# Kernel tuning notes

Measured on AMD Instinct MI355X. Metric: run time of the kernel, lower is better.

## Reference

```python
import jax, jax.numpy as jnp
from jax import lax
import numpy as np

D_MODEL = 1024
BATCH = 4
SEQ = 8192
DEPTH = 1

EPS = 1e-6
D_FF = 2816
Q_BLOCK = 128
NEG = -1e30
FORCE_SCORE = 1e4
NSA_HEADS = 8
NSA_KV_GROUPS = 2
NSA_HPG = NSA_HEADS // NSA_KV_GROUPS
NSA_DK = 64
NSA_DV = 64
CMP_LEN = 32
CMP_STRIDE = 16
CMP_HID = 256
SEL_LEN = 64
SEL_TOPK = 16
WINDOW = 512
MLA_HEADS = 8
MLA_NOPE = 64
MLA_ROPE = 32
MLA_V = 64
MLA_Q_RANK = 256
MLA_KV_RANK = 128
ROPE_THETA = 10000.0
IN_SIZES = (NSA_HEADS * NSA_DK, 6 * NSA_KV_GROUPS * NSA_DK, 3 * NSA_HEADS, MLA_Q_RANK, MLA_KV_RANK, MLA_ROPE, 2 * D_MODEL)
D_IN = sum(IN_SIZES)


def rms_norm(x, g):
    xf = x.astype(jnp.float32)
    y = xf * lax.rsqrt(jnp.mean(xf * xf, axis=-1, keepdims=True) + EPS)
    return (y * g.astype(jnp.float32)).astype(x.dtype)


def swiglu(x, w_gate, w_up, w_down):
    return (jax.nn.silu(x @ w_gate) * (x @ w_up)) @ w_down


def masked_softmax(s, mask):
    s = jnp.where(mask, s, NEG)
    m = jnp.max(s, axis=-1, keepdims=True)
    e = jnp.exp(s - m) * mask
    return e / jnp.maximum(jnp.sum(e, axis=-1, keepdims=True), 1e-30)


def alibi_slopes(n):
    return (2.0 ** (-8.0 * np.arange(1, n + 1, dtype=np.float32) / n)).astype(np.float32)


def apply_rope(x, pos):
    half = x.shape[-1] // 2
    freqs = jnp.asarray(ROPE_THETA ** (-np.arange(half, dtype=np.float32) / half), jnp.float32)
    ang = pos.astype(jnp.float32)[:, None] * freqs[None, :]
    cos = jnp.cos(ang)[None, :, None, :]
    sin = jnp.sin(ang)[None, :, None, :]
    xf = x.astype(jnp.float32)
    x1, x2 = xf[..., :half], xf[..., half:]
    return jnp.concatenate([x1 * cos - x2 * sin, x1 * sin + x2 * cos], axis=-1).astype(x.dtype)


def nsa_compress(kv, pos_emb, w1, w2):
    b, s, g, d = kv.shape
    n_c = (s - CMP_LEN) // CMP_STRIDE + 1
    idx = np.arange(n_c)[:, None] * CMP_STRIDE + np.arange(CMP_LEN)[None, :]
    blocks = kv[:, idx] + pos_emb[None, None, :, None, :]
    blocks = blocks.transpose(0, 1, 3, 2, 4).reshape(b, n_c, g, CMP_LEN * d)
    return jax.nn.gelu(blocks @ w1) @ w2


def nsa_attention(q, k_cmp, v_cmp, k_slc, v_slc, k_win, v_win, branch_gates,
                  cmp_pos_k, cmp_w1_k, cmp_w2_k, cmp_pos_v, cmp_w1_v, cmp_w2_v):
    b, s, h, d = q.shape
    g, hg = NSA_KV_GROUPS, NSA_HPG
    n_c = (s - CMP_LEN) // CMP_STRIDE + 1
    n_sel = s // SEL_LEN
    top_k = min(SEL_TOPK, n_sel)
    n_tok = top_k * SEL_LEN
    kc = nsa_compress(k_cmp, cmp_pos_k, cmp_w1_k, cmp_w2_k)
    vc = nsa_compress(v_cmp, cmp_pos_v, cmp_w1_v, cmp_w2_v)
    cmp_end = jnp.asarray(np.arange(n_c) * CMP_STRIDE + CMP_LEN - 1, jnp.int32)
    c0 = np.arange(n_c) * CMP_STRIDE
    s0 = np.arange(n_sel) * SEL_LEN
    overlap = np.clip(np.minimum(c0[:, None] + CMP_LEN, s0[None, :] + SEL_LEN)
                      - np.maximum(c0[:, None], s0[None, :]), 0, None)
    overlap = jnp.asarray(overlap / CMP_LEN, jnp.float32)
    ks_blocks = k_slc.reshape(b, n_sel, SEL_LEN, g, d).transpose(0, 3, 1, 2, 4)
    vs_blocks = v_slc.reshape(b, n_sel, SEL_LEN, g, NSA_DV).transpose(0, 3, 1, 2, 4)
    kw = jnp.pad(k_win, ((0, 0), (WINDOW, 0), (0, 0), (0, 0)))
    vw = jnp.pad(v_win, ((0, 0), (WINDOW, 0), (0, 0), (0, 0)))
    qg = (q * NSA_DK ** -0.5).reshape(b, s, g, hg, d)
    gates = jax.nn.sigmoid(branch_gates.astype(jnp.float32)).reshape(b, s, g, hg, 3)
    slopes = jnp.asarray(alibi_slopes(h)).reshape(g, hg)[None, :, :, None, None]
    gather_blocks = jax.vmap(jax.vmap(lambda blk, ix: blk[ix]))
    sel_offsets = jnp.arange(SEL_LEN)
    blk_ids = jnp.arange(n_sel)
    win_offsets = jnp.arange(Q_BLOCK + WINDOW) - WINDOW

    def one_block(qi):
        q0 = qi * Q_BLOCK
        t = q0 + jnp.arange(Q_BLOCK)
        qb = lax.dynamic_slice_in_dim(qg, q0, Q_BLOCK, axis=1)
        gb = lax.dynamic_slice_in_dim(gates, q0, Q_BLOCK, axis=1)
        dist_c = t[:, None] - cmp_end[None, :]
        s_c = jnp.einsum('btghd,bigd->bghti', qb, kc).astype(jnp.float32) - slopes * dist_c.astype(jnp.float32)
        p_c = masked_softmax(s_c, dist_c >= 0)
        o_c = jnp.einsum('bghti,bigd->btghd', p_c.astype(vc.dtype), vc)
        imp = jnp.einsum('bghti,ij->bgtj', p_c, overlap)
        cur = (t // SEL_LEN)[:, None]
        forced = (blk_ids[None, :] == 0) | (blk_ids[None, :] == cur) | (blk_ids[None, :] == cur - 1)
        imp = jnp.where(blk_ids[None, :] <= cur, jnp.where(forced, FORCE_SCORE, imp), NEG)
        _, sel = lax.top_k(imp, top_k)
        ksel = gather_blocks(ks_blocks, sel).reshape(b, g, Q_BLOCK, n_tok, d)
        vsel = gather_blocks(vs_blocks, sel).reshape(b, g, Q_BLOCK, n_tok, NSA_DV)
        pos_s = (sel[..., None] * SEL_LEN + sel_offsets).reshape(b, g, Q_BLOCK, n_tok)
        dist_s = (t[None, None, :, None] - pos_s)[:, :, None]
        s_s = jnp.einsum('btghd,bgtnd->bghtn', qb, ksel).astype(jnp.float32) - slopes * dist_s.astype(jnp.float32)
        p_s = masked_softmax(s_s, dist_s >= 0)
        o_s = jnp.einsum('bghtn,bgtnd->btghd', p_s.astype(vsel.dtype), vsel)
        kwb = lax.dynamic_slice_in_dim(kw, q0, Q_BLOCK + WINDOW, axis=1)
        vwb = lax.dynamic_slice_in_dim(vw, q0, Q_BLOCK + WINDOW, axis=1)
        pos_w = q0 + win_offsets
        dist_w = t[:, None] - pos_w[None, :]
        mask_w = (dist_w >= 0) & (dist_w < WINDOW) & (pos_w[None, :] >= 0)
        s_w = jnp.einsum('btghd,bsgd->bghts', qb, kwb).astype(jnp.float32) - slopes * dist_w.astype(jnp.float32)
        p_w = masked_softmax(s_w, mask_w)
        o_w = jnp.einsum('bghts,bsgd->btghd', p_w.astype(vwb.dtype), vwb)
        o = gb[..., 0:1] * o_c + gb[..., 1:2] * o_s + gb[..., 2:3] * o_w
        return o.astype(q.dtype).reshape(b, Q_BLOCK, h * NSA_DV)

    out = lax.map(one_block, jnp.arange(s // Q_BLOCK))
    return out.transpose(1, 0, 2, 3).reshape(b, s, h * NSA_DV)


def mla_attention(c_q, c_kv, k_pe, q_norm_g, w_uq, kv_norm_g, w_ukv):
    b, s, _ = c_q.shape
    h = MLA_HEADS
    pos = jnp.arange(s)
    q = (rms_norm(c_q, q_norm_g) @ w_uq).reshape(b, s, h, MLA_NOPE + MLA_ROPE)
    kv = (rms_norm(c_kv, kv_norm_g) @ w_ukv).reshape(b, s, h, MLA_NOPE + MLA_V)
    q_pe = apply_rope(q[..., MLA_NOPE:], pos)
    k_rot = apply_rope(k_pe[:, :, None, :], pos)
    qf = jnp.concatenate([q[..., :MLA_NOPE], q_pe], axis=-1) * (MLA_NOPE + MLA_ROPE) ** -0.5
    k = jnp.concatenate([kv[..., :MLA_NOPE], jnp.broadcast_to(k_rot, (b, s, h, MLA_ROPE))], axis=-1)
    v = kv[..., MLA_NOPE:]

    def one_block(qi):
        q0 = qi * Q_BLOCK
        t = q0 + jnp.arange(Q_BLOCK)
        qb = lax.dynamic_slice_in_dim(qf, q0, Q_BLOCK, axis=1)
        sc = jnp.einsum('bthd,bshd->bhts', qb, k).astype(jnp.float32)
        sc = jnp.where(pos[None, :] <= t[:, None], sc, NEG)
        p = jax.nn.softmax(sc, axis=-1)
        o = jnp.einsum('bhts,bshd->bthd', p.astype(v.dtype), v)
        return o.reshape(b, Q_BLOCK, h * MLA_V)

    out = lax.map(one_block, jnp.arange(s // Q_BLOCK))
    return out.transpose(1, 0, 2, 3).reshape(b, s, h * MLA_V)


def setup_inputs(seed: int = 0) -> dict:
    key = jax.random.key(seed)
    ks = jax.random.split(key, 32)

    def dense(k, shape, fan_in):
        return jax.random.normal(k, shape, jnp.float32) * fan_in ** -0.5

    def gain(k, n):
        return 1.0 + 0.05 * jax.random.normal(k, (n,), jnp.float32)

    d_nsa = NSA_HEADS * NSA_DV
    d_mla = MLA_HEADS * MLA_V
    return {
        'x': jax.random.normal(ks[0], (BATCH, SEQ, D_MODEL), jnp.float32),
        'ff1_pre_g': gain(ks[1], D_MODEL),
        'ff1_post_g': gain(ks[2], D_MODEL),
        'ff1_w_gate': dense(ks[3], (D_MODEL, D_FF), D_MODEL),
        'ff1_w_up': dense(ks[4], (D_MODEL, D_FF), D_MODEL),
        'ff1_w_down': dense(ks[5], (D_FF, D_MODEL), D_FF),
        'mix_pre_g': gain(ks[6], D_MODEL),
        'mix_post_g': gain(ks[7], D_MODEL),
        'w_in': dense(ks[8], (D_MODEL, D_IN), D_MODEL),
        'cmp_pos_k': 0.1 * jax.random.normal(ks[9], (CMP_LEN, NSA_DK), jnp.float32),
        'cmp_w1_k': dense(ks[10], (CMP_LEN * NSA_DK, CMP_HID), CMP_LEN * NSA_DK),
        'cmp_w2_k': dense(ks[11], (CMP_HID, NSA_DK), CMP_HID),
        'cmp_pos_v': 0.1 * jax.random.normal(ks[12], (CMP_LEN, NSA_DV), jnp.float32),
        'cmp_w1_v': dense(ks[13], (CMP_LEN * NSA_DV, CMP_HID), CMP_LEN * NSA_DV),
        'cmp_w2_v': dense(ks[14], (CMP_HID, NSA_DV), CMP_HID),
        'mla_q_norm_g': gain(ks[15], MLA_Q_RANK),
        'mla_w_uq': dense(ks[16], (MLA_Q_RANK, MLA_HEADS * (MLA_NOPE + MLA_ROPE)), MLA_Q_RANK),
        'mla_kv_norm_g': gain(ks[17], MLA_KV_RANK),
        'mla_w_ukv': dense(ks[18], (MLA_KV_RANK, MLA_HEADS * (MLA_NOPE + MLA_V)), MLA_KV_RANK),
        'w_proj_nsa': dense(ks[19], (d_nsa, D_MODEL), d_nsa),
        'w_proj_mla': dense(ks[20], (d_mla, D_MODEL), d_mla),
        'w_out': dense(ks[21], (D_MODEL, D_MODEL), D_MODEL),
        'ff2_pre_g': gain(ks[22], D_MODEL),
        'ff2_post_g': gain(ks[23], D_MODEL),
        'ff2_w_gate': dense(ks[24], (D_MODEL, D_FF), D_MODEL),
        'ff2_w_up': dense(ks[25], (D_MODEL, D_FF), D_MODEL),
        'ff2_w_down': dense(ks[26], (D_FF, D_MODEL), D_FF),
    }


def reference(x, ff1_pre_g, ff1_post_g, ff1_w_gate, ff1_w_up, ff1_w_down, mix_pre_g, mix_post_g, w_in,
              cmp_pos_k, cmp_w1_k, cmp_w2_k, cmp_pos_v, cmp_w1_v, cmp_w2_v,
              mla_q_norm_g, mla_w_uq, mla_kv_norm_g, mla_w_ukv, w_proj_nsa, w_proj_mla, w_out,
              ff2_pre_g, ff2_post_g, ff2_w_gate, ff2_w_up, ff2_w_down):
    b, s, _ = x.shape
    split_at = [int(v) for v in np.cumsum(IN_SIZES)[:-1]]
    for _layer in range(DEPTH):
        x = x + 0.5 * rms_norm(swiglu(rms_norm(x, ff1_pre_g), ff1_w_gate, ff1_w_up, ff1_w_down), ff1_post_g)
        hmix = rms_norm(x, mix_pre_g)
        z = hmix @ w_in
        q_nsa, kv_nsa, g_nsa, c_q, c_kv, k_pe, g_merge = jnp.split(z, split_at, axis=-1)
        q_nsa = q_nsa.reshape(b, s, NSA_HEADS, NSA_DK)
        kv_nsa = kv_nsa.reshape(b, s, 6, NSA_KV_GROUPS, NSA_DK)
        g_nsa = g_nsa.reshape(b, s, NSA_HEADS, 3)
        y_nsa = nsa_attention(q_nsa, kv_nsa[:, :, 0], kv_nsa[:, :, 1], kv_nsa[:, :, 2], kv_nsa[:, :, 3],
                              kv_nsa[:, :, 4], kv_nsa[:, :, 5], g_nsa,
# ... rest of the reference not shown
```

## Files before the change

kernel.hip:

```cpp
#include <hip/hip_runtime.h>
#include <hip/hip_cooperative_groups.h>
#include <cstdio>
#include <cstdint>
namespace cg = cooperative_groups;
namespace pg8 {
#define PG8_LAS __attribute__((address_space(3)))
typedef unsigned short bf16_t;
typedef short bf16x8 __attribute__((ext_vector_type(8)));
typedef float f32x4 __attribute__((ext_vector_type(4)));
typedef unsigned u32x4 __attribute__((ext_vector_type(4)));
constexpr int BM = 256, BK = 64, HALF = 128, HTB = HALF * BK * 2  , STAGE_BYTES = 8 * HTB, NXCD = 8, WGM = 8;

__host__ __device__ __forceinline__ int lds_byte(int r, int c) { const int st = (r >> 4) * 2 + (c >> 5), rr = r & 15, cc = c & 31, ob = rr * 64 + cc * 2; return st * 1024 + (ob ^ (((ob >> 9) & 1) << 5)); }
__host__ __device__ __forceinline__ void stage_rc(int b, int& R, int& C) { const int st = b / 1024, sb = b % 1024, swz = sb ^ (((sb >> 9) & 1) << 5); R = (st >> 1) * 16 + swz / 64; C = (st & 1) * 32 + (swz % 64) / 2; }
__host__ __device__ __forceinline__ int perm32(int rho) { const int n = rho >> 4, i = rho & 15; return 8 * (i >> 2) + 4 * n + (i & 3); }

struct Unit { int pm, pn; };
struct Gemm { const bf16_t* A; const bf16_t* Bt; int M, N, K; };

struct StaticOrder {
    int nM, nN, nwg, G, c;
    __host__ __device__ void init(int M, int N, int G_, int c_) { nM = M / BM; nN = N / BM; nwg = nM * nN; G = G_; c = c_; }
    __host__ __device__ bool next(int i, Unit& u) const {
        const long L = (long)i * G + c; if (L >= nwg) return false;
// ... 64 lines not shown
        const char* nA = has_next ? (const char*)g.A + (size_t)nxt.pm * tstep : cA; const char* nB = has_next ? (const char*)g.Bt + (size_t)nxt.pn * tstep : cB;
        for (int t = 0; t < nt; t += 2) {
            const bool last = (t == nt - 2);
            const char* a1 = cA + (size_t)(t + 1) * kstep;
            const char* a2 = last ? nA : cA + (size_t)(t + 2) * kstep; const char* b2 = last ? nB : cB + (size_t)(t + 2) * kstep;
            const char* a3 = a2 + kstep; const char* b3 = b2 + kstep;
            if (last && has_next) S.a_ready(nxt);
            if constexpr (SP2) {
            PG8_LDB(B0, 0, 0); PG8_LDB(B1, 0, 1); PG8_SCHED; PG8_LDA(At, 0, 0); PG8_STAGE(PG8_SA(1, 1), a1 + hstep, voffA);
            PG8_WAIT_V(8); PG8_WAIT_L(0); PG8_BAR; PG8_MMA(0, 0, At, B0); PG8_MMA(0, 1, At, B1); PG8_BAR; PG8_SCHED;
            PG8_LDA(At, 0, 1); PG8_STAGE(PG8_SB(0, 0), b2, voffB); PG8_STAGE(PG8_SB(0, 1), b2 + hstep, voffB); PG8_STAGE(PG8_SA(0, 0), a2, voffA);
            PG8_WAIT_V(8); PG8_WAIT_L(0); PG8_BAR; PG8_MMA(1, 0, At, B0); PG8_MMA(1, 1, At, B1); PG8_BAR; PG8_SCHED;
            PG8_LDB(B0, 1, 0); PG8_LDB(B1, 1, 1); PG8_SCHED; PG8_LDA(At, 1, 0); PG8_STAGE(PG8_SA(0, 1), a2 + hstep, voffA);
            PG8_WAIT_V(8); PG8_WAIT_L(0); PG8_BAR; PG8_MMA(0, 0, At, B0); PG8_MMA(0, 1, At, B1); PG8_BAR; PG8_SCHED;
            PG8_LDA(At, 1, 1); PG8_STAGE(PG8_SB(1, 0), b3, voffB); PG8_STAGE(PG8_SB(1, 1), b3 + hstep, voffB); PG8_STAGE(PG8_SA(1, 0), a3, voffA);
            PG8_WAIT_V(8); PG8_WAIT_L(0); PG8_BAR; PG8_MMA(1, 0, At, B0); PG8_MMA(1, 1, At, B1); PG8_BAR; PG8_SCHED;
            } else {
            PG8_LDB(B0, 0, 0); PG8_SCHED; PG8_LDA(At, 0, 0); PG8_STAGE(PG8_SA(1, 1), a1 + hstep, voffA);
            PG8_WAIT_L(8); PG8_BAR; PG8_WAIT_L(0); PG8_MMA(0, 0, At, B0); PG8_BAR; PG8_SCHED;
            PG8_LDB(B1, 0, 1); PG8_STAGE(PG8_SB(0, 0), b2, voffB);
            PG8_BAR; PG8_WAIT_L(0); PG8_MMA(0, 1, At, B1); PG8_BAR;
            PG8_LDA(At, 0, 1); PG8_STAGE(PG8_SA(0, 0), a2, voffA);
            PG8_BAR; PG8_WAIT_L(0); PG8_MMA(1, 0, At, B0); PG8_BAR; PG8_SCHED;
            PG8_STAGE(PG8_SB(0, 1), b2 + hstep, voffB);
            PG8_WAIT_V(6); PG8_BAR; PG8_MMA(1, 1, At, B1); PG8_BAR;
            PG8_LDB(B0, 1, 0); PG8_SCHED; PG8_LDA(At, 1, 0); PG8_STAGE(PG8_SA(0, 1), a2 + hstep, voffA);
            PG8_WAIT_L(8); PG8_BAR; PG8_WAIT_L(0); PG8_MMA(0, 0, At, B0); PG8_BAR; PG8_SCHED;
            PG8_LDB(B1, 1, 1); PG8_STAGE(PG8_SB(1, 0), b3, voffB);
            PG8_BAR; PG8_WAIT_L(0); PG8_MMA(0, 1, At, B1); PG8_BAR;
            PG8_LDA(At, 1, 1); PG8_STAGE(PG8_SA(1, 0), a3, voffA);
            PG8_BAR; PG8_WAIT_L(0); PG8_MMA(1, 0, At, B0); PG8_BAR; PG8_SCHED;
            PG8_STAGE(PG8_SB(1, 1), b3 + hstep, voffB);
            PG8_WAIT_V(6); PG8_BAR; PG8_MMA(1, 1, At, B1); PG8_BAR;
            }
        }
        if constexpr (ALIGN_EPI) { if (wr == 0) PG8_BAR; }
        if constexpr (!Epi::AFTER_DRAIN) { E(acc, cur, wr, wc, fr, fq); S.done(cur); }
        if (!has_next) break;
#pragma unroll
        for (int a = 0; a < 2; ++a)
#pragma unroll
            for (int b = 0; b < 2; ++b)
#pragma unroll
                for (int m = 0; m < 4; ++m)
#pragma unroll
                    for (int n = 0; n < 2; ++n) acc[a][b][m][n] = (f32x4){0.f, 0.f, 0.f, 0.f};
        cur = nxt; cA = nA; cB = nB; ++ui;
        if constexpr (ALIGN_EPI) { if (wr == 1) PG8_BAR; }
    }
    PG8_WAIT_V(0);
    if constexpr (!ALIGN_EPI) { if (wr == 0) PG8_BAR; }
    PG8_BAR;
    if constexpr (Epi::AFTER_DRAIN) { E.fused(acc, cur, wr, wc, fr, fq, lds, wid, lane); S.done(cur); }
#undef PG8_SA
#undef PG8_SB
#undef PG8_STAGE
#undef PG8_LDA
#undef PG8_LDB
#undef PG8_MMA
#undef PG8_WAIT_V
#undef PG8_WAIT_L
#undef PG8_BAR
#undef PG8_SCHED
}
}

#ifndef PG8_SP2
#define PG8_SP2 true
#endif
#ifndef MK_PER_PHASE
#define MK_PER_PHASE 0
#endif

namespace mk {
using pg8::bf16x8; using pg8::f32x4; using pg8::u32x4; using pg8::Unit; using pg8::Gemm; using pg8::StaticOrder;
typedef unsigned short bf16;
typedef float f32x16 __attribute__((ext_vector_type(16)));
typedef unsigned u32x2 __attribute__((ext_vector_type(2)));
typedef float f32x2_t __attribute__((ext_vector_type(2)));
typedef __bf16 bf16x2_t __attribute__((ext_vector_type(2)));
#define LAS __attribute__((address_space(3)))
#define LDS_WAIT() asm volatile("s_waitcnt lgkmcnt(0)" ::: "memory")

constexpr int NB = 4, SEQ = 8192, DM = 1024, MTOK = NB * SEQ, DFF = 2816;
constexpr float EPS = 1e-6f, NEGF = -1e30f;
constexpr int NPHASE = 15;
constexpr int NWAVES = 8;
constexpr size_t MiB = 1u << 20;
constexpr size_t SZ_WGU = (size_t)5632 * 1024 * 2, SZ_WD = (size_t)1024 * 2816 * 2, SZ_WIN = (size_t)3840 * 1024 * 2;
constexpr size_t O_WGU1 = 0, O_WD1 = O_WGU1 + SZ_WGU, O_WGU2 = O_WD1 + SZ_WD, O_WD2 = O_WGU2 + SZ_WGU, O_WIN = O_WD2 + SZ_WD,
                 O_WPN = O_WIN + SZ_WIN, O_WPM = O_WPN + MiB, O_WOUT = O_WPM + MiB, O_WUQ = O_WOUT + 2 * MiB, O_WUKV = O_WUQ + 768 * 256 * 2,
                 O_CW1K = O_WUKV + 1024 * 128 * 2, O_CW1V = O_CW1K + MiB, O_WEND = O_CW1V + MiB;
static_assert(O_WEND <= 48 * MiB - 4096, "weights");
constexpr size_t O_CTL = 48 * MiB - 4096;
constexpr size_t O_A1 = 48 * MiB;
constexpr size_t O_IM2K = 48 * MiB, O_IM2V = 64 * MiB, O_CQN = 80 * MiB, O_CKVN = 96 * MiB, O_KR = 104 * MiB, O_HK = 106 * MiB, O_HV = 108 * MiB,
                 O_KC = 110 * MiB, O_VCT = 110 * MiB + 512 * 1024;
constexpr size_t O_MG = 48 * MiB;
constexpr size_t O_H = 112 * MiB;
constexpr size_t O_Z1 = 112 * MiB, O_QN = 192 * MiB, O_YM = 224 * MiB, O_KM = 256 * MiB;
constexpr size_t O_F = 288 * MiB, O_GM = 288 * MiB;
constexpr size_t O_QM = 416 * MiB, O_VTM = 464 * MiB, O_VTS = 496 * MiB, O_VTW = 504 * MiB, O_END = 512 * MiB;
constexpr int Z1P = 1280;
constexpr int LDS_BYTES = 147456;
constexpr int L_KB = 0, KB_SZ = 13312, L_VB = 2 * KB_SZ, VB_SZ = 8704, L_IMP = L_VB + 2 * VB_SZ, IMP_P = 132, L_SELM = L_IMP + 64 * IMP_P * 4, L_WUN = L_SELM + 1024, L_ATT_END = L_WUN + 128;
static_assert(L_ATT_END <= 131072, "attention LDS");

__device__ __forceinline__ int mk_lane() { int l; asm volatile("v_mbcnt_lo_u32_b32 %0, -1, 0\n\tv_mbcnt_hi_u32_b32 %0, -1, %0" : "=v"(l)); return l; }
__device__ __forceinline__ void grid_barrier(unsigned* ctr, unsigned target, int tid) {
    asm volatile("s_waitcnt vmcnt(0)" ::: "memory");
    __syncthreads();
    if (tid == 0) {
        __builtin_amdgcn_fence(__ATOMIC_RELEASE, "agent");
        asm volatile("s_waitcnt vmcnt(0)" ::: "memory");
        __hip_atomic_fetch_add(ctr, 1u, __ATOMIC_RELAXED, __HIP_MEMORY_SCOPE_AGENT);
        while (__hip_atomic_load(ctr, __ATOMIC_RELAXED, __HIP_MEMORY_SCOPE_AGENT) < target) __builtin_amdgcn_s_sleep(2);
        __builtin_amdgcn_fence(__ATOMIC_ACQUIRE, "agent");
        asm volatile("s_waitcnt vmcnt(0)" ::: "memory");
    }
    __syncthreads();
}
__device__ __forceinline__ unsigned cvtpk(float lo, float hi) { f32x2_t v = {lo, hi}; bf16x2_t b = __builtin_convertvector(v, bf16x2_t); return __builtin_bit_cast(unsigned, b); }
__device__ __forceinline__ float bflo(unsigned w) { return __builtin_bit_cast(float, w << 16); }
__device__ __forceinline__ float bfhi(unsigned w) { return __builtin_bit_cast(float, w & 0xffff0000u); }
__device__ __forceinline__ float bf2f(bf16 b) { return __builtin_bit_cast(float, (unsigned)b << 16); }
__device__ __forceinline__ bf16 f2bf(float f) { return (bf16)(cvtpk(f, 0.f) & 0xffffu); }
__device__ __forceinline__ float wave_sum(float v) {
#pragma unroll
    for (int o = 1; o < 64; o <<= 1) v += __shfl_xor(v, o);
    return v;
}
__device__ __forceinline__ float sigmoidf(float x) { return 1.f / (1.f + __expf(-x)); }
__device__ __forceinline__ float gelu_tanh(float x) { const float u = 0.7978845608028654f * (x + 0.044715f * x * x * x); const float t = 1.f - 2.f / (__expf(2.f * u) + 1.f); return 0.5f * x * (1.f + t); }
__device__ __forceinline__ void rope_cs(int pos, int j, float& c, float& s) {
    const float freq = __builtin_amdgcn_exp2f(-(float)j * 0.8304820237218406f);
    const float ang = (float)pos * freq;
    double rev = (double)ang * 0.15915494309189535; rev -= __builtin_rint(rev);
    const float fr = (float)rev;
    s = __builtin_amdgcn_sinf(fr); c = __builtin_amdgcn_cosf(fr);
}

struct MapPlain { __device__ __forceinline__ int col(int r) const { return r; } __device__ __forceinline__ int drow(int r) const { return r; } };
struct MapGU { int sel; __device__ __forceinline__ int col(int r) const { return r; } __device__ __forceinline__ int drow(int r) const { return (r >> 7) * 256 + sel * 128 + (r & 127); } };
struct MapWin { __device__ __forceinline__ int drow(int r) const { return r; } __device__ __forceinline__ int col(int r) const {
    int col;
    if (r < 1280) col = r; else if (r < 1536) col = 1304 + (r - 1280); else if (r < 1664) col = 1560 + (r - 1536); else if (r < 1696) col = 1688 + (r - 1664);
    else if (r < 1720) col = 1280 + (r - 1696); else if (r < 1792) col = -1; else col = 1720 + (r - 1792);
    return col; } };
struct MapUkv { __device__ __forceinline__ int drow(int r) const { return r; } __device__ __forceinline__ int col(int r) const {
    if (r < 512) return (r >> 6) * 128 + (r & 63); const int rr = r - 512; return (rr >> 6) * 128 + 64 + (rr & 63); } };
template <class Map> __device__ __forceinline__ void transpose_mat(const float* W, int N, const Map mp, int K, int Nvirt, bf16* WT, LAS float* scr, int gw, int NGW, int lane) {
    const int nblk = Nvirt / 32, nitems = (K / 64) * nblk;
    for (int it = gw; it < nitems; it += NGW) {
        const int kb = it / nblk, nb = it % nblk, k0 = 64 * kb, n0 = 32 * nb;
        const int col = mp.col(n0 + (lane & 31));
#pragma unroll 8
        for (int i = 0; i < 32; ++i) { const int kk = 2 * i + (lane >> 5); scr[kk * 33 + (lane & 31)] = (col >= 0) ? W[(size_t)(k0 + kk) * N + col] : 0.f; }
        LDS_WAIT();
        const int c = lane & 7;
#pragma unroll
        for (int j = 0; j < 4; ++j) { const int n = (lane >> 3) + 8 * j; const LAS float* s = scr + (8 * c) * 33 + n;
            u32x4 o; o.x = cvtpk(s[0 * 33], s[1 * 33]); o.y = cvtpk(s[2 * 33], s[3 * 33]); o.z = cvtpk(s[4 * 33], s[5 * 33]); o.w = cvtpk(s[6 * 33], s[7 * 33]);
            *(u32x4*)(WT + (size_t)mp.drow(n0 + n) * K + k0 + 8 * c) = o; }
        LDS_WAIT();
    }
}

__device__ __forceinline__ void rms_row_to_bf16(const f32x4 (&v)[4], const float* gain, bf16* orow, int lane) {
    float ss = 0.f;
#pragma unroll
    for (int j = 0; j < 4; ++j) ss += (v[j].x * v[j].x + v[j].y * v[j].y) + (v[j].z * v[j].z + v[j].w * v[j].w);
    const float r = rsqrtf(wave_sum(ss) * (1.f / DM) + EPS);
#pragma unroll
    for (int j = 0; j < 4; ++j) { const f32x4 g = *(const f32x4*)(gain + 4 * (lane + 64 * j)); const f32x4 o = v[j] * r * g;
        u32x2 w; w.x = cvtpk(o.x, o.y); w.y = cvtpk(o.z, o.w); *(u32x2*)(orow + 4 * (lane + 64 * j)) = w; }
}
template <bool NEXT> __device__ __forceinline__ void rowop(const float* F, const float* base, float coef, const float* gpost, float* xout, const float* gnext, bf16* A1, int gw, int NGW, int lane) {
// ... 397 lines not shown
        for (int kt = kt_first; kt <= kt_last; ++kt) {
            const bool more = kt < kt_last;
            if (more) { sk = *(const u32x4*)(ksrc + (size_t)(kt + 1) * 64 * Z1P); sv = *(const u32x4*)(vsrc + (kt + 1) * 64); }
            const LAS char* Kb = lds + L_KB + par * KB_SZ; const LAS char* Vb = lds + L_VB + par * VB_SZ;
            f32x16 cin; fill16(cin, sl4 - mref - slope * (float)(t - kt * 64));
            f32x16 s0 = qk_sub<4>(Kb, 144, 0, qr, cin, r32, hi), s1 = qk_sub<4>(Kb, 144, 1, qr, cin, r32, hi);
#pragma unroll
            for (int r = 0; r < 16; ++r) { s0[r] = __builtin_fmaf(slope, (float)((r & 3) + 8 * (r >> 2)), s0[r]); s1[r] = __builtin_fmaf(slope, (float)((r & 3) + 8 * (r >> 2) + 32), s1[r]); }
            if (kt * 64 + 63 > tw0 || kt * 64 < tw0 + 7 - 511) {
#pragma unroll
                for (int r = 0; r < 16; ++r) { const int d0_ = t - (kt * 64 + crow(r, hi)), d1_ = d0_ - 32;
                    if (!(d0_ >= 0 && d0_ < 512)) s0[r] = NEGF; if (!(d1_ >= 0 && d1_ < 512)) s1[r] = NEGF; }
            }
            sm_tile(s0, s1, mref, thr, l, o0, o1);
            pv_sub(o0, o1, Vb, 0, s0, r32, hi); pv_sub(o0, o1, Vb, 1, s1, r32, hi);
            if (more) NSA_STORE(par ^ 1, true);
            __syncthreads();
            par ^= 1;
        }
        l += __shfl_xor(l, 32);
        const float sc = g2 / fmaxf(l, 1e-30f);
#pragma unroll
        for (int r = 0; r < 16; ++r) { out0[r] += sc * o0[r]; out1[r] += sc * o1[r]; }
    }
#undef NSA_STORE
    bf16* orow = QN + rowq * 512 + head * 64 + 4 * hi;
#pragma unroll
    for (int a = 0; a < 4; ++a) {
        u32x2 w; w.x = cvtpk(out0[4 * a], out0[4 * a + 1]); w.y = cvtpk(out0[4 * a + 2], out0[4 * a + 3]); *(u32x2*)(orow + 8 * a) = w;
        w.x = cvtpk(out1[4 * a], out1[4 * a + 1]); w.y = cvtpk(out1[4 * a + 2], out1[4 * a + 3]); *(u32x2*)(orow + 32 + 8 * a) = w;
    }
}

struct Args { const float* in[27]; float* out; unsigned char* ws; int ph_lo, ph_hi; };
enum { I_X = 0, I_F1PRE, I_F1POST, I_F1G, I_F1U, I_F1D, I_MPRE, I_MPOST, I_WIN, I_CPK, I_CW1K, I_CW2K, I_CPV, I_CW1V, I_CW2V, I_QNG, I_WUQ, I_KVNG, I_WUKV, I_WPN, I_WPM, I_WOUT, I_F2PRE, I_F2POST, I_F2G, I_F2U, I_F2D };

__global__ void __launch_bounds__(NWAVES * 64, 2) fwd_kernel(Args args) {
    extern __shared__ __attribute__((aligned(16))) unsigned char lds_raw[];
    LAS unsigned char* lds = (LAS unsigned char*)lds_raw;
    const int wave = __builtin_amdgcn_readfirstlane((int)threadIdx.x >> 6);
    const int G = gridDim.x, c = blockIdx.x;
    const int NGW = G * NWAVES, NGT = G * NWAVES * 64;
#define IDS() const int lane = mk_lane(); const int tid = wave * 64 + lane; const int gw = c * NWAVES + wave; const int gt = c * (NWAVES * 64) + tid; (void)tid; (void)gw; (void)gt
#define WGU1 ((bf16*)(args.ws + O_WGU1))
#define WD1 ((bf16*)(args.ws + O_WD1))
#define WGU2 ((bf16*)(args.ws + O_WGU2))
#define WD2 ((bf16*)(args.ws + O_WD2))
#define WIN ((bf16*)(args.ws + O_WIN))
#define WPN ((bf16*)(args.ws + O_WPN))
#define WPM ((bf16*)(args.ws + O_WPM))
#define WOUT ((bf16*)(args.ws + O_WOUT))
#define WUQ ((bf16*)(args.ws + O_WUQ))
#define WUKV ((bf16*)(args.ws + O_WUKV))
#define CW1K ((bf16*)(args.ws + O_CW1K))
#define CW1V ((bf16*)(args.ws + O_CW1V))
#define A1 ((bf16*)(args.ws + O_A1))
#define IM2K ((bf16*)(args.ws + O_IM2K))
#define IM2V ((bf16*)(args.ws + O_IM2V))
#define CQN ((bf16*)(args.ws + O_CQN))
#define CKVN ((bf16*)(args.ws + O_CKVN))
#define KR ((bf16*)(args.ws + O_KR))
#define HK ((bf16*)(args.ws + O_HK))
#define HV ((bf16*)(args.ws + O_HV))
#define KC ((bf16*)(args.ws + O_KC))
#define VCT ((bf16*)(args.ws + O_VCT))
#define MG ((bf16*)(args.ws + O_MG))
#define H ((bf16*)(args.ws + O_H))
#define Z1 ((bf16*)(args.ws + O_Z1))
#define QN ((bf16*)(args.ws + O_QN))
#define YM ((bf16*)(args.ws + O_YM))
#define KM ((bf16*)(args.ws + O_KM))
#define GM ((bf16*)(args.ws + O_GM))
#define QM ((bf16*)(args.ws + O_QM))
#define VTM ((bf16*)(args.ws + O_VTM))
#define VTS ((bf16*)(args.ws + O_VTS))
#define VTW ((bf16*)(args.ws + O_VTW))
#define F ((float*)(args.ws + O_F))
#define X (args.out)
    typedef const float* cfp_t;
    const __attribute__((address_space(4))) cfp_t* in = (const __attribute__((address_space(4))) cfp_t*)__builtin_amdgcn_kernarg_segment_ptr();
    asm volatile("" : "+s"(in));
    const int lo = args.ph_lo, hi_ph = args.ph_hi;
#define IN(k) (lo <= (k) && (k) < hi_ph)
    unsigned* const barctr = (unsigned*)(args.ws + O_CTL);
#if MK_PER_PHASE
#define SEAM(k) do { } while (0)
#else
    if (lo == 0 && hi_ph == NPHASE) { cg::grid_group grid = cg::this_grid(); grid.sync(); }
#define SEAM(k) do { if (IN(k) && IN((k) + 1)) { const int l_ = mk_lane(); grid_barrier(barctr, (unsigned)((k) + 1) * (unsigned)G, wave * 64 + l_); } } while (0)
#endif
#define GEMM_CALL(EPI, A_, B_, M_, N_, K_, cc, E_) do { Gemm g_{(const pg8::bf16_t*)(A_), (const pg8::bf16_t*)(B_), (M_), (N_), (K_)}; StaticOrder S_; S_.init((M_), (N_), G, (cc)); \
        const int l_ = mk_lane(); pg8::gemm_phase<EPI, StaticOrder, false, PG8_SP2>(lds, g_, S_, (E_), wave, l_); } while (0)

    if (IN(0)) {
        IDS();
        LAS float* scr = (LAS float*)(lds + wave * 16384);
        transpose_mat(in[I_F1G], DFF, MapGU{0}, 1024, DFF, WGU1, scr, gw, NGW, lane);
        transpose_mat(in[I_F1U], DFF, MapGU{1}, 1024, DFF, WGU1, scr, gw, NGW, lane);
        transpose_mat(in[I_F1D], 1024, MapPlain{}, 2816, 1024, WD1, scr, gw, NGW, lane);
        transpose_mat(in[I_WIN], 3768, MapWin{}, 1024, 3840, WIN, scr, gw, NGW, lane);
        transpose_mat(in[I_F2G], DFF, MapGU{0}, 1024, DFF, WGU2, scr, gw, NGW, lane);
        transpose_mat(in[I_F2U], DFF, MapGU{1}, 1024, DFF, WGU2, scr, gw, NGW, lane);
        transpose_mat(in[I_F2D], 1024, MapPlain{}, 2816, 1024, WD2, scr, gw, NGW, lane);
        transpose_mat(in[I_WPN], 1024, MapPlain{}, 512, 1024, WPN, scr, gw, NGW, lane);
        transpose_mat(in[I_WPM], 1024, MapPlain{}, 512, 1024, WPM, scr, gw, NGW, lane);
        transpose_mat(in[I_WOUT], 1024, MapPlain{}, 1024, 1024, WOUT, scr, gw, NGW, lane);
        transpose_mat(in[I_WUQ], 768, MapPlain{}, 256, 768, WUQ, scr, gw, NGW, lane);
        transpose_mat(in[I_WUKV], 1024, MapUkv{}, 128, 1024, WUKV, scr, gw, NGW, lane);
        transpose_mat(in[I_CW1K], 256, MapPlain{}, 2048, 256, CW1K, scr, gw, NGW, lane);
        transpose_mat(in[I_CW1V], 256, MapPlain{}, 2048, 256, CW1V, scr, gw, NGW, lane);
        for (int m = gw; m < MTOK; m += NGW) { const f32x4* xr = (const f32x4*)(in[I_X] + (size_t)m * DM) + lane; f32x4 v[4];
#pragma unroll
            for (int j = 0; j < 4; ++j) v[j] = xr[64 * j];
            rms_row_to_bf16(v, in[I_F1PRE], A1 + (size_t)m * DM, lane); }
        __syncthreads();
    }
    SEAM(0);
    if (IN(1)) GEMM_CALL(EpiSwiglu, A1, WGU1, MTOK, 5632, 1024, c, (EpiSwiglu{H}));
    SEAM(1);
#ifdef PROBE_FFN2
    if (IN(2)) GEMM_CALL(EpiF32, H, WD1, MTOK, 1024, 2816, c, (EpiF32{F, DM}));
    if (IN(1)) GEMM_CALL(EpiSwiglu, A1, WGU1, MTOK, 5632, 1024, c, (EpiSwiglu{H}));
#endif
    if (IN(2)) GEMM_CALL(EpiF32, H, WD1, MTOK, 1024, 2816, c, (EpiF32{F, DM}));
    SEAM(2);
    if (IN(3)) { IDS(); rowop<true>(F, in[I_X], 0.5f, in[I_F1POST], X, in[I_MPRE], A1, gw, NGW, lane); }
    SEAM(3);
    if (IN(4)) GEMM_CALL(EpiWin, A1, WIN, MTOK, 3840, 1024, c, (EpiWin{QN, Z1, GM, VTS, VTW}));
    SEAM(4);
    if (IN(5)) {
        IDS();
        for (int ch = gt; ch < 2 * 4096 * 256; ch += NGT) {
            const int kv = ch >> 20, r = (ch >> 8) & 4095, c8 = ch & 255, l = c8 >> 3, d0 = (c8 & 7) * 8, bgi = r >> 9, i = r & 511, b = bgi >> 1, g = bgi & 1;
            u32x4 o = (u32x4){0u, 0u, 0u, 0u};
            if (i < 511) {
                const u32x4 z = *(const u32x4*)(Z1 + ((size_t)b * SEQ + 16 * i + l) * Z1P + kv * 128 + g * 64 + d0);
                const float* pe = (kv ? in[I_CPV] : in[I_CPK]) + l * 64 + d0; const f32x4 p0 = *(const f32x4*)pe, p1 = *(const f32x4*)(pe + 4);
                o.x = cvtpk(bflo(z.x) + p0.x, bfhi(z.x) + p0.y); o.y = cvtpk(bflo(z.y) + p0.z, bfhi(z.y) + p0.w); o.z = cvtpk(bflo(z.z) + p1.x, bfhi(z.z) + p1.y); o.w = cvtpk(bflo(z.w) + p1.z, bfhi(z.w) + p1.w);
            }
            *(u32x4*)((kv ? IM2V : IM2K) + (size_t)r * 2048 + c8 * 8) = o;
        }
        for (int m = gw; m < MTOK; m += NGW) {
            const bf16* zr = Z1 + (size_t)m * Z1P;
            { const u32x2 w = *(const u32x2*)(zr + 768 + 4 * lane); const float a0 = bflo(w.x), a1 = bfhi(w.x), a2 = bflo(w.y), a3 = bfhi(w.y);
              const float r = rsqrtf(wave_sum((a0 * a0 + a1 * a1) + (a2 * a2 + a3 * a3)) * (1.f / 256.f) + EPS); const f32x4 gq = *(const f32x4*)(in[I_QNG] + 4 * lane);
              u32x2 o; o.x = cvtpk(a0 * r * gq.x, a1 * r * gq.y); o.y = cvtpk(a2 * r * gq.z, a3 * r * gq.w); *(u32x2*)(CQN + (size_t)m * 256 + 4 * lane) = o; }
            { const unsigned w = *(const unsigned*)(zr + 1024 + 2 * lane); const float a0 = bflo(w), a1 = bfhi(w);
              const float r = rsqrtf(wave_sum(a0 * a0 + a1 * a1) * (1.f / 128.f) + EPS); const float gk0 = in[I_KVNG][2 * lane], gk1 = in[I_KVNG][2 * lane + 1];
              *(unsigned*)(CKVN + (size_t)m * 128 + 2 * lane) = cvtpk(a0 * r * gk0, a1 * r * gk1); }
            if (lane < 16) { const float x1 = bf2f(zr[1152 + lane]), x2 = bf2f(zr[1152 + 16 + lane]); float cs, sn; rope_cs(m & 8191, lane, cs, sn);
              KR[(size_t)m * 32 + lane] = f2bf(x1 * cs - x2 * sn); KR[(size_t)m * 32 + 16 + lane] = f2bf(x1 * sn + x2 * cs); }
        }
    }
    SEAM(5);
    if (IN(6)) {
        GEMM_CALL(EpiGelu, IM2K, CW1K, 4096, 256, 2048, c, (EpiGelu{HK, 256}));
        GEMM_CALL(EpiGelu, IM2V, CW1V, 4096, 256, 2048, (c + G / 2) % G, (EpiGelu{HV, 256}));
        GEMM_CALL(EpiQup, CQN, WUQ, MTOK, 768, 256, c, (EpiQup{QM}));
        GEMM_CALL(EpiKVup, CKVN, WUKV, MTOK, 1024, 128, c, (EpiKVup{KM, VTM}));
    }
    SEAM(6);
    if (IN(7)) {
        IDS();
        for (int idx = gt; idx < 2 * 4096 * 64; idx += NGT) {
            const int kv = idx >> 18, r = (idx >> 6) & 4095, d = idx & 63;
            const bf16* hrow = (kv ? HV : HK) + (size_t)r * 256; const float* w2 = (kv ? in[I_CW2V] : in[I_CW2K]) + d;
            float acc = 0.f;
            for (int j8 = 0; j8 < 32; ++j8) { const u32x4 hw = *(const u32x4*)(hrow + j8 * 8); const float* wp = w2 + (size_t)j8 * 8 * 64;
                acc += bflo(hw.x) * wp[0] + bfhi(hw.x) * wp[64] + bflo(hw.y) * wp[128] + bfhi(hw.y) * wp[192] + bflo(hw.z) * wp[256] + bfhi(hw.z) * wp[320] + bflo(hw.w) * wp[384] + bfhi(hw.w) * wp[448]; }
            if (kv == 0) KC[(size_t)r * 64 + d] = f2bf(acc); else VCT[((size_t)(r >> 9) * 64 + d) * 512 + (r & 511)] = f2bf(acc);
        }
    }
// ... 7 lines not shown
        for (int i = 0; i * G < 1024; ++i) { const int p = (i & 1) ? (G - 1 - c) : c, uu = i * G + p;
            if (uu < 1024) { const int qb = 31 - (uu >> 5), bh = uu & 31;
#ifndef NO_MLA
 mla_unit(bh >> 3, bh & 7, qb, QM, KM, KR, VTM, YM, al, wave, lane);
#endif
 } }
        for (int i = 0; i * G < 1024; ++i) { const int p = (i & 1) ? (G - 1 - c) : c, uu = i * G + p;
            if (uu < 1024) { const int tile = 127 - (uu >> 3), bgi = uu & 7;
#ifndef NO_NSA
 nsa_unit(bgi >> 1, bgi & 1, tile, QN, Z1, KC, VCT, VTS, VTW, al, wave, lane);
#endif
 } }
    }
    SEAM(8);
    if (IN(9)) {
        GEMM_CALL(EpiProj<false>, QN, WPN, MTOK, 1024, 512, c, (EpiProj<false>{GM, MG}));
        GEMM_CALL(EpiProj<true>, YM, WPM, MTOK, 1024, 512, c, (EpiProj<true>{GM, MG}));
    }
    SEAM(9);
    if (IN(10)) GEMM_CALL(EpiF32, MG, WOUT, MTOK, 1024, 1024, c, (EpiF32{F, DM}));
    SEAM(10);
    if (IN(11)) { IDS(); rowop<true>(F, X, 1.0f, in[I_MPOST], X, in[I_F2PRE], A1, gw, NGW, lane); }
    SEAM(11);
    if (IN(12)) GEMM_CALL(EpiSwiglu, A1, WGU2, MTOK, 5632, 1024, c, (EpiSwiglu{H}));
    SEAM(12);
    if (IN(13)) GEMM_CALL(EpiF32, H, WD2, MTOK, 1024, 2816, c, (EpiF32{F, DM}));
    SEAM(13);
    if (IN(14)) { IDS(); rowop<false>(F, X, 0.5f, in[I_F2POST], X, nullptr, nullptr, gw, NGW, lane); }
#undef IN
#undef IDS
#undef SEAM
#undef GEMM_CALL
#undef WGU1
#undef WD1
#undef WGU2
#undef WD2
#undef WIN
#undef WPN
#undef WPM
#undef WOUT
#undef WUQ
#undef WUKV
#undef CW1K
#undef CW1V
#undef A1
#undef IM2K
#undef IM2V
#undef CQN
#undef CKVN
#undef KR
#undef HK
#undef HV
#undef KC
#undef VCT
#undef MG
#undef H
#undef Z1
#undef QN
#undef YM
#undef KM
#undef GM
#undef QM
#undef VTM
#undef VTS
#undef VTW
#undef F
#undef X
}
}

extern "C" void kernel_launch(void* const* d_in, const int* in_sizes, int n_in, void* d_out, int out_size, void* d_ws, size_t ws_size, hipStream_t stream) {
    using namespace mk;
    static int grid = 0;
    if (grid == 0) {
        if (n_in != 27 || out_size != MTOK * DM || ws_size < O_END) { fprintf(stderr, "kernel_launch: unexpected problem (n_in %d out %d ws %zu)\n", n_in, out_size, ws_size); grid = -1; return; }
        int dev = 0, cus = 0, per_cu = 0;
        hipGetDevice(&dev); hipDeviceGetAttribute(&cus, hipDeviceAttributeMultiprocessorCount, dev);
        if (hipFuncSetAttribute((const void*)fwd_kernel, hipFuncAttributeMaxDynamicSharedMemorySize, LDS_BYTES) != hipSuccess) { fprintf(stderr, "kernel_launch: hipFuncSetAttribute failed\n"); grid = -1; return; }
        if (hipOccupancyMaxActiveBlocksPerMultiprocessor(&per_cu, (const void*)fwd_kernel, NWAVES * 64, LDS_BYTES) != hipSuccess || per_cu < 1) { fprintf(stderr, "kernel_launch: occupancy query says %d\n", per_cu); per_cu = 1; }
        (void)hipGetLastError();
        grid = cus * per_cu;
    }
    if (grid < 0) return;
    if (hipMemsetAsync((char*)d_ws + O_CTL, 0, 4096, stream) != hipSuccess) { fprintf(stderr, "kernel_launch: memset failed\n"); return; }
    Args a{};
    for (int i = 0; i < 27; ++i) a.in[i] = (const float*)d_in[i];
    a.out = (float*)d_out; a.ws = (unsigned char*)d_ws;
#if MK_PER_PHASE
    for (int ph = 0; ph < NPHASE; ++ph) { a.ph_lo = ph; a.ph_hi = ph + 1; hipLaunchKernelGGL(fwd_kernel, dim3(grid), dim3(NWAVES * 64), LDS_BYTES, stream, a); }
#else
    a.ph_lo = 0; a.ph_hi = NPHASE;
    void* kargs[] = {&a};
    hipError_t e = hipLaunchCooperativeKernel((const void*)fwd_kernel, dim3(grid), dim3(NWAVES * 64), kargs, LDS_BYTES, stream);
    if (e != hipSuccess) fprintf(stderr, "cooperative launch failed: %s (grid %d)\n", hipGetErrorString(e), grid);
#endif
}
```

Measured before the change: 3.348 ms.

## Replace flat grid barrier with hierarchical per-XCD two-level barrier

Swaps the single global-counter grid barrier between phases for a two-level barrier. Workgroups first arrive on a counter for their own XCD, and only the last arriver per XCD touches a top-level counter, then releases its XCD through a per-XCD generation word. This is meant to cut atomic contention and cross-die traffic on one shared counter at each of the phase seams. It adds per-die counters read from the hardware XCC id, spin timeouts, and a larger control region. It also risks subtle memory-ordering bugs.

```diff
diff --git a/kernel.hip b/kernel.hip
--- a/kernel.hip
+++ b/kernel.hip
@@ -170,6 +170,74 @@
 #define LAS __attribute__((address_space(3)))
 #define LDS_WAIT() asm volatile("s_waitcnt lgkmcnt(0)" ::: "memory")
 
+#define XB_TMO      128
+#define XB_XCNT(j)  (256  + 64 * (j))
+#define XB_XSUB(j)  (1280 + 64 * (j))
+#define XB_XGEN(j)  (2304 + 64 * (j))
+#define XB_TOP      3328
+#define XB_TOPGEN   3392
+#define XCD_BAR_WORDS 3456
+#define XB_SPIN_CAP (1u << 18)
+
+__device__ __forceinline__ unsigned xb_ld(unsigned* p)              { return __hip_atomic_load(p, __ATOMIC_RELAXED, __HIP_MEMORY_SCOPE_AGENT); }
+__device__ __forceinline__ unsigned xb_add(unsigned* p, unsigned v) { return __hip_atomic_fetch_add(p, v, __ATOMIC_RELAXED, __HIP_MEMORY_SCOPE_AGENT); }
+__device__ __forceinline__ unsigned xb_xcc_id() { return (unsigned)__builtin_amdgcn_s_getreg((3 << 11) | 20) & 0xFu; }
+#define XB_SPIN(cond, bar) do { unsigned _sp = 0; while (cond) { __builtin_amdgcn_s_sleep(1); \
+    if ((++_sp & 255u) == 0u) { if (xb_ld(&(bar)[XB_TMO])) break; if (_sp > XB_SPIN_CAP) { atomicAdd(&(bar)[XB_TMO], 1u); break; } } } } while (0)
+
+struct XcdBarrier {
+    unsigned* bar; unsigned x;
+    volatile LAS unsigned* st;
+};
+
+__device__ __forceinline__ XcdBarrier xcd_barrier_post(unsigned* bar, volatile LAS unsigned* st, const int tid) {
+    XcdBarrier b; b.bar = bar; b.x = xb_xcc_id(); b.st = st;
+    if (tid == 0) (void)xb_add(&bar[XB_XCNT(b.x)], 1u);
+    return b;
+}
+__device__ __forceinline__ void xcd_barrier_complete(unsigned* bar, unsigned x, unsigned& nloc, unsigned& nx) {
+    const unsigned G = gridDim.x * gridDim.y * gridDim.z;
+    unsigned sum, cnt, mine, sp = 0u;
+    for (;;) {
+        sum = 0u; cnt = 0u; mine = 0u;
+#pragma unroll
+        for (unsigned j = 0; j < 16; ++j) { const unsigned c = xb_ld(&bar[XB_XCNT(j)]); sum += c; cnt += (c > 0u) ? 1u : 0u; mine = (j == x) ? c : mine; }
+        if (sum == G) break;
+        __builtin_amdgcn_s_sleep(1);
+        if ((++sp & 255u) == 0u) { if (xb_ld(&bar[XB_TMO])) break; if (sp > XB_SPIN_CAP) { atomicAdd(&bar[XB_TMO], 1u); break; } }
+    }
+    nloc = mine > 0u ? mine : 1u; nx = cnt > 0u ? cnt : 1u;
+}
+
+__device__ __forceinline__ void xcd_barrier(const XcdBarrier& b, const int tid) {
+    asm volatile("s_waitcnt vmcnt(0)" ::: "memory");
+    __syncthreads();
+    if (tid == 0) {
+        unsigned* bar = b.bar;
+        __builtin_amdgcn_s_waitcnt(0);
+        unsigned nloc = b.st[0], nx = b.st[1];
+        if (nloc == 0u) { xcd_barrier_complete(bar, b.x, nloc, nx); b.st[0] = nloc; b.st[1] = nx; }
+        const unsigned old = xb_add(&bar[XB_XSUB(b.x)], 1u);
+        const unsigned gen = old / nloc;
+        if (old + 1u == (gen + 1u) * nloc) {
+            __builtin_amdgcn_fence(__ATOMIC_RELEASE, "agent");
+            asm volatile("s_waitcnt vmcnt(0)" ::: "memory");
+            const unsigned og = xb_add(&bar[XB_TOP], 1u);
+            const unsigned tg = og / nx;
+            if (og + 1u == (tg + 1u) * nx) xb_add(&bar[XB_TOPGEN], 1u);
+            else XB_SPIN(xb_ld(&bar[XB_TOPGEN]) == tg, bar);
+            __builtin_amdgcn_fence(__ATOMIC_ACQUIRE, "agent");
+            xb_add(&bar[XB_XGEN(b.x)], 1u);
+            asm volatile("s_waitcnt vmcnt(0)" ::: "memory");
+        } else {
+            XB_SPIN(xb_ld(&bar[XB_XGEN(b.x)]) == gen, bar);
+            __builtin_amdgcn_fence(__ATOMIC_ACQUIRE, "agent");
+            asm volatile("s_waitcnt vmcnt(0)" ::: "memory");
+        }
+    }
+    __syncthreads();
+}
+
 constexpr int NB = 4, SEQ = 8192, DM = 1024, MTOK = NB * SEQ, DFF = 2816;
 constexpr float EPS = 1e-6f, NEGF = -1e30f;
 constexpr int NPHASE = 15;
@@ -179,8 +247,8 @@
 constexpr size_t O_WGU1 = 0, O_WD1 = O_WGU1 + SZ_WGU, O_WGU2 = O_WD1 + SZ_WD, O_WD2 = O_WGU2 + SZ_WGU, O_WIN = O_WD2 + SZ_WD,
                  O_WPN = O_WIN + SZ_WIN, O_WPM = O_WPN + MiB, O_WOUT = O_WPM + MiB, O_WUQ = O_WOUT + 2 * MiB, O_WUKV = O_WUQ + 768 * 256 * 2,
                  O_CW1K = O_WUKV + 1024 * 128 * 2, O_CW1V = O_CW1K + MiB, O_WEND = O_CW1V + MiB;
-static_assert(O_WEND <= 48 * MiB - 4096, "weights");
-constexpr size_t O_CTL = 48 * MiB - 4096;
+static_assert(O_WEND <= 48 * MiB - 16384, "weights");
+constexpr size_t O_CTL = 48 * MiB - 16384;
 constexpr size_t O_A1 = 48 * MiB;
 constexpr size_t O_IM2K = 48 * MiB, O_IM2V = 64 * MiB, O_CQN = 80 * MiB, O_CKVN = 96 * MiB, O_KR = 104 * MiB, O_HK = 106 * MiB, O_HV = 108 * MiB,
                  O_KC = 110 * MiB, O_VCT = 110 * MiB + 512 * 1024;
@@ -744,12 +812,14 @@
     asm volatile("" : "+s"(in));
     const int lo = args.ph_lo, hi_ph = args.ph_hi;
 #define IN(k) (lo <= (k) && (k) < hi_ph)
-    unsigned* const barctr = (unsigned*)(args.ws + O_CTL);
 #if MK_PER_PHASE
 #define SEAM(k) do { } while (0)
 #else
     if (lo == 0 && hi_ph == NPHASE) { cg::grid_group grid = cg::this_grid(); grid.sync(); }
-#define SEAM(k) do { if (IN(k) && IN((k) + 1)) { const int l_ = mk_lane(); grid_barrier(barctr, (unsigned)((k) + 1) * (unsigned)G, wave * 64 + l_); } } while (0)
+    volatile LAS unsigned* xst = (volatile LAS unsigned*)(lds + 131072 + 512);
+    XcdBarrier xbar;
+    { const int l_ = mk_lane(); const int t_ = wave * 64 + l_; if (t_ < 2) xst[t_] = 0u; __syncthreads(); xbar = xcd_barrier_post((unsigned*)(args.ws + O_CTL), xst, t_); }
+#define SEAM(k) do { if (IN(k) && IN((k) + 1)) { const int l_ = mk_lane(); xcd_barrier(xbar, wave * 64 + l_); } } while (0)
 #endif
 #define GEMM_CALL(EPI, A_, B_, M_, N_, K_, cc, E_) do { Gemm g_{(const pg8::bf16_t*)(A_), (const pg8::bf16_t*)(B_), (M_), (N_), (K_)}; StaticOrder S_; S_.init((M_), (N_), G, (cc)); \
         const int l_ = mk_lane(); pg8::gemm_phase<EPI, StaticOrder, false, PG8_SP2>(lds, g_, S_, (E_), wave, l_); } while (0)
@@ -923,7 +993,7 @@
         grid = cus * per_cu;
     }
     if (grid < 0) return;
-    if (hipMemsetAsync((char*)d_ws + O_CTL, 0, 4096, stream) != hipSuccess) { fprintf(stderr, "kernel_launch: memset failed\n"); return; }
+    if (hipMemsetAsync((char*)d_ws + O_CTL, 0, 16384, stream) != hipSuccess) { fprintf(stderr, "kernel_launch: memset failed\n"); return; }
     Args a{};
     for (int i = 0; i < 27; ++i) a.in[i] = (const float*)d_in[i];
     a.out = (float*)d_out; a.ws = (unsigned char*)d_ws;
```

New measurement: 3.189 ms. -4.7%, faster.
